# Kernel optimization log

Hardware: AMD Instinct MI355X
Metric: run time of the kernel (lower is better)

Reference implementation:

```python
"""Hybrid parallel-branch backbone for a flow-matching generator over latent tokens.

Runs DEPTH layers of one trunk. Each layer is a single adaLN-modulated mixer sub-layer.
Three softmax token mixers run in parallel on the same normalised input:
  A: grouped-query attention with per-head QK RMS-norm and 2-D axial rotary positions,
  B: multi-head latent attention (low-rank compressed KV, decoupled 2-D rotary key),
  C: differential attention (difference of two softmax maps, learned lambda, per-head subln).
Each branch output is multiplied by its own SiLU gate path, projected to D_MODEL,
merged by per-channel sigmoid gates, and passed through one output projection.
Context tokens are an un-noised prefix that shares all layer weights, is modulated by
c_ctx, and reads only context keys; latent queries read all context keys plus all
latent keys in one softmax.

Inputs:  x (BATCH, SEQ, D_MODEL), c (BATCH, D_MODEL), ctx (BATCH, CTX_LEN, D_MODEL),
         c_ctx (D_MODEL,), per-layer parameters stacked on a leading DEPTH axis.
Output:  latent stream (BATCH, SEQ, D_MODEL).
"""
import math
import jax
import jax.numpy as jnp
from jax import lax
import numpy as np

D_MODEL = 2048
BATCH = 4
SEQ = 4096
DEPTH = 4

GRID_W = 64
CTX_LEN = 256
Q_BLOCK = 128
ROPE_THETA = 10000.0
EPS = 1e-6

HEAD_DIM = 128
BRANCH_WIDTH = 1024
N_BRANCHES = 3
GQA_HEADS = 8
GQA_KV_HEADS = 2
GQA_GROUP = GQA_HEADS // GQA_KV_HEADS
MLA_HEADS = 8
MLA_NOPE = 128
MLA_ROPE = 64
MLA_V = 128
MLA_KV_RANK = 512
DIFF_HEADS = 8
DIFF_QK = 64
DIFF_V = 128

IN_SIZES = (
    GQA_HEADS * HEAD_DIM,
    GQA_KV_HEADS * HEAD_DIM,
    GQA_KV_HEADS * HEAD_DIM,
    MLA_HEADS * (MLA_NOPE + MLA_ROPE),
    MLA_KV_RANK,
    MLA_ROPE,
    DIFF_HEADS * 2 * DIFF_QK,
    DIFF_HEADS * 2 * DIFF_QK,
    DIFF_HEADS * DIFF_V,
    N_BRANCHES * BRANCH_WIDTH,
    N_BRANCHES * D_MODEL,
)
IN_COLS = sum(IN_SIZES)


def rms_norm(x, w):
    x32 = x.astype(jnp.float32)
    y = x32 * lax.rsqrt(jnp.mean(jnp.square(x32), axis=-1, keepdims=True) + EPS)
    return (y * w.astype(jnp.float32)).astype(x.dtype)


def axial_rope_tables(pos_row, pos_col, rot_dim):
    axis_dim = rot_dim // 2
    inv_freq = ROPE_THETA ** (-jnp.arange(0, axis_dim, 2, dtype=jnp.float32) / axis_dim)
    ang_r = pos_row[:, None] * inv_freq
    ang_c = pos_col[:, None] * inv_freq
    ang = jnp.concatenate([ang_r, ang_r, ang_c, ang_c], axis=-1)
    return jnp.cos(ang), jnp.sin(ang)


def rotate_half(x):
    x1, x2 = jnp.split(x, 2, axis=-1)
    return jnp.concatenate([-x2, x1], axis=-1)


def apply_axial_rope(x, tab):
    cos, sin = tab
    shape = (cos.shape[0],) + (1,) * (x.ndim - 3) + (cos.shape[1],)
    cos = cos.reshape(shape).astype(x.dtype)
    sin = sin.reshape(shape).astype(x.dtype)
    xr, xc = jnp.split(x, 2, axis=-1)
    rot = jnp.concatenate([rotate_half(xr), rotate_half(xc)], axis=-1)
    return x * cos + rot * sin


def attn_probs(q, k):
    s = jnp.einsum('bqhgd,bkhd->bhgqk', q.astype(jnp.float32), k.astype(jnp.float32))
    return jax.nn.softmax(s * (q.shape[-1] ** -0.5), axis=-1)


def attn_apply(p, v):
    return jnp.einsum('bhgqk,bkhd->bqhgd', p.astype(v.dtype), v)


def sweep_query_blocks(fn, qs):
    b, n = qs[0].shape[:2]
    nblk = n // Q_BLOCK
    to_blocks = lambda a: jnp.moveaxis(a.reshape((b, nblk, Q_BLOCK) + a.shape[2:]), 1, 0)
    from_blocks = lambda a: jnp.moveaxis(a, 0, 1).reshape((b, n) + a.shape[3:])
    out = lax.map(fn, tuple(to_blocks(q) for q in qs))
    return jax.tree_util.tree_map(from_blocks, out)


def stream_qkv(h, p, tabs):
    b, n, _ = h.shape
    splits = [int(i) for i in np.cumsum(IN_SIZES)[:-1]]
    (gq, gk, gv, mq, mckv, mkr, dq, dk, dv, gate_in, merge_in) = jnp.split(h @ p['w_in'], splits, axis=-1)
    gq = rms_norm(gq.reshape(b, n, GQA_KV_HEADS, GQA_GROUP, HEAD_DIM), p['gqa_q_norm'])
    gk = rms_norm(gk.reshape(b, n, GQA_KV_HEADS, HEAD_DIM), p['gqa_k_norm'])
    gv = gv.reshape(b, n, GQA_KV_HEADS, HEAD_DIM)
    mq = mq.reshape(b, n, MLA_HEADS, 1, MLA_NOPE + MLA_ROPE)
    mq_nope = rms_norm(mq[..., :MLA_NOPE], p['mla_q_nope_norm'])
    mq_rope = rms_norm(mq[..., MLA_NOPE:], p['mla_q_rope_norm'])
    c_kv = rms_norm(mckv, p['mla_kv_norm'])
    mk_nope = rms_norm((c_kv @ p['mla_w_uk']).reshape(b, n, MLA_HEADS, MLA_NOPE), p['mla_k_nope_norm'])
    mv = (c_kv @ p['mla_w_uv']).reshape(b, n, MLA_HEADS, MLA_V)
    mk_rope = rms_norm(mkr, p['mla_k_rope_norm'])[:, :, None, :]
    dq = rms_norm(dq.reshape(b, n, DIFF_HEADS, 2, DIFF_QK), p['diff_q_norm'])
    dk = rms_norm(dk.reshape(b, n, DIFF_HEADS, 2, DIFF_QK), p['diff_k_norm'])
    dv = dv.reshape(b, n, DIFF_HEADS, DIFF_V)
    if tabs is not None:
        gq = apply_axial_rope(gq, tabs[HEAD_DIM])
        gk = apply_axial_rope(gk, tabs[HEAD_DIM])
        mq_rope = apply_axial_rope(mq_rope, tabs[MLA_ROPE])
        mk_rope = apply_axial_rope(mk_rope, tabs[MLA_ROPE])
        dq = apply_axial_rope(dq, tabs[DIFF_QK])
        dk = apply_axial_rope(dk, tabs[DIFF_QK])
    mq = jnp.concatenate([mq_nope, mq_rope], axis=-1)
    mk = jnp.concatenate([mk_nope, jnp.broadcast_to(mk_rope, (b, n, MLA_HEADS, MLA_ROPE))], axis=-1)
    queries = (gq, mq, dq[:, :, :, 0:1, :], dq[:, :, :, 1:2, :])
    kv = (gk, gv, mk, mv, dk[:, :, :, 0, :], dk[:, :, :, 1, :], dv)
    return queries, kv, gate_in, merge_in


def attend_all(queries, kv, lam):
    gq, mq, dq1, dq2 = queries
    gk, gv, mk, mv, dk1, dk2, dv = kv
    o_a = attn_apply(attn_probs(gq, gk), gv)
    o_b = attn_apply(attn_probs(mq, mk), mv)
    o_c = attn_apply(attn_probs(dq1, dk1) - lam * attn_probs(dq2, dk2), dv)
    return o_a, o_b, o_c


def merge_branches(outs, gate_in, merge_in, p, lam_init):
    o_a, o_b, o_c = outs
    b, n = gate_in.shape[:2]
    o_c = rms_norm(o_c.reshape(b, n, DIFF_HEADS, DIFF_V), p['diff_subln']) * (1.0 - lam_init)
    branches = (o_a.reshape(b, n, BRANCH_WIDTH), o_b.reshape(b, n, BRANCH_WIDTH), o_c.reshape(b, n, BRANCH_WIDTH))
    g = jnp.split(jax.nn.silu(gate_in), N_BRANCHES, axis=-1)
    m = jnp.split(jax.nn.sigmoid(merge_in + p['b_merge']), N_BRANCHES, axis=-1)
    y = (m[0] * ((branches[0] * g[0]) @ p['w_br_gqa'])
         + m[1] * ((branches[1] * g[1]) @ p['w_br_mla'])
         + m[2] * ((branches[2] * g[2]) @ p['w_br_diff']))
    return y @ p['w_out']


def setup_inputs(seed: int = 0) -> dict:
    key = jax.random.key(seed)
    ks = jax.random.split(key, 32)
    counter = iter(range(32))

    def nrm(shape, scale):
        return jax.random.normal(ks[next(counter)], shape, jnp.float32) * scale

    def gain(dim):
        return 1.0 + nrm((DEPTH, dim), 0.02)

    L = DEPTH
    return {
        'x': nrm((BATCH, SEQ, D_MODEL), 1.0),
        'c': nrm((BATCH, D_MODEL), 1.0),
        'ctx': nrm((BATCH, CTX_LEN, D_MODEL), 1.0),
        'c_ctx': nrm((D_MODEL,), 1.0),
        'norm_w': gain(D_MODEL),
        'w_ada': nrm((L, D_MODEL, 3 * D_MODEL), 0.5 * D_MODEL ** -0.5),
        'b_ada': nrm((L, 3 * D_MODEL), 0.01),
        'w_in': nrm((L, D_MODEL, IN_COLS), D_MODEL ** -0.5),
        'b_merge': nrm((L, N_BRANCHES * D_MODEL), 0.01),
        'gqa_q_norm': gain(HEAD_DIM),
        'gqa_k_norm': gain(HEAD_DIM),
        'mla_q_nope_norm': gain(MLA_NOPE),
        'mla_q_rope_norm': gain(MLA_ROPE),
        'mla_kv_norm': gain(MLA_KV_RANK),
        'mla_w_uk': nrm((L, MLA_KV_RANK, MLA_HEADS * MLA_NOPE), MLA_KV_RANK ** -0.5),
        'mla_w_uv': nrm((L, MLA_KV_RANK, MLA_HEADS * MLA_V), MLA_KV_RANK ** -0.5),
        'mla_k_nope_norm': gain(MLA_NOPE),
        'mla_k_rope_norm': gain(MLA_ROPE),
        'diff_q_norm': gain(DIFF_QK),
        'diff_k_norm': gain(DIFF_QK),
        'diff_lambda_q1': nrm((L, DIFF_QK), 0.1),
        'diff_lambda_k1': nrm((L, DIFF_QK), 0.1),
        'diff_lambda_q2': nrm((L, DIFF_QK), 0.1),
        'diff_lambda_k2': nrm((L, DIFF_QK), 0.1),
        'diff_subln': gain(DIFF_V),
        'w_br_gqa': nrm((L, BRANCH_WIDTH, D_MODEL), BRANCH_WIDTH ** -0.5),
        'w_br_mla': nrm((L, BRANCH_WIDTH, D_MODEL), BRANCH_WIDTH ** -0.5),
        'w_br_diff': nrm((L, BRANCH_WIDTH, D_MODEL), BRANCH_WIDTH ** -0.5),
        'w_out': nrm((L, D_MODEL, D_MODEL), D_MODEL ** -0.5),
    }


def reference(x, c, ctx, c_ctx, norm_w, w_ada, b_ada, w_in, b_merge,
              gqa_q_norm, gqa_k_norm,
              mla_q_nope_norm, mla_q_rope_norm, mla_kv_norm, mla_w_uk, mla_w_uv,
              mla_k_nope_norm, mla_k_rope_norm,
              diff_q_norm, diff_k_norm, diff_lambda_q1, diff_lambda_k1,
              diff_lambda_q2, diff_lambda_k2, diff_subln,
              w_br_gqa, w_br_mla, w_br_diff, w_out):
    n = x.shape[1]
    rows = n // GRID_W
    pos_row = jnp.repeat(jnp.arange(rows, dtype=jnp.float32), GRID_W)
    pos_col = jnp.tile(jnp.arange(GRID_W, dtype=jnp.float32), rows)
    tabs = {d: axial_rope_tables(pos_row, pos_col, d) for d in (HEAD_DIM, MLA_ROPE, DIFF_QK)}

    silu_c = jax.nn.silu(c)
    silu_cc = jax.nn.silu(c_ctx)
    for l in range(DEPTH):
        p = dict(
            w_in=w_in[l], b_merge=b_merge[l],
            gqa_q_norm=gqa_q_norm[l], gqa_k_norm=gqa_k_norm[l],
            mla_q_nope_norm=mla_q_nope_norm[l], mla_q_rope_norm=mla_q_rope_norm[l],
            mla_kv_norm=mla_kv_norm[l], mla_w_uk=mla_w_uk[l], mla_w_uv=mla_w_uv[l],
            mla_k_nope_norm=mla_k_nope_norm[l], mla_k_rope_norm=mla_k_rope_norm[l],
            diff_q_norm=diff_q_norm[l], diff_k_norm=diff_k_norm[l], diff_subln=diff_subln[l],
            w_br_gqa=w_br_gqa[l], w_br_mla=w_br_mla[l], w_br_diff=w_br_diff[l], w_out=w_out[l],
        )
        shift, scale, gate = jnp.split(silu_c @ w_ada[l] + b_ada[l], 3, axis=-1)
        shift_c, scale_c, gate_c = jnp.split(silu_cc @ w_ada[l] + b_ada[l], 3, axis=-1)
        h_lat = rms_norm(x, norm_w[l]) * (1.0 + scale[:, None, :]) + shift[:, None, :]
        h_ctx = rms_norm(ctx, norm_w[l]) * (1.0 + scale_c) + shift_c

        q_lat, kv_lat, gate_lat, merge_lat = stream_qkv(h_lat, p, tabs)
        q_ctx, kv_ctx, gate_ctx, merge_ctx = stream_qkv(h_ctx, p, None)

        lam_init = 0.8 - 0.6 * math.exp(-0.3 * l)
        lam = (jnp.exp(jnp.sum(diff_lambda_q1[l].astype(jnp.float32) * diff_lambda_k1[l].astype(jnp.float32)))
               - jnp.exp(jnp.sum(diff_lambda_q2[l].astype(jnp.float32) * diff_lambda_k2[l].astype(jnp.float32)))
               + lam_init)

        kv_all = tuple(jnp.concatenate([kc, kl], axis=1) for kc, kl in zip(kv_ctx, kv_lat))
        o_lat = sweep_query_blocks(lambda qb: attend_all(qb, kv_all, lam), q_lat)
        out_lat = merge_branches(o_lat, gate_lat, merge_lat, p, lam_init)
        if l < DEPTH - 1:
            o_ctx = attend_all(q_ctx, kv_ctx, lam)
            out_ctx = merge_branches(o_ctx, gate_ctx, merge_ctx, p, lam_init)
            ctx = ctx + gate_c * out_ctx
        x = x + gate[:, None, :] * out_lat
    return x
```

## Files before the change

kernel.hip:

```cpp
#include <hip/hip_runtime.h>
#include <hip/hip_cooperative_groups.h>
#include <cstdio>
#include <cstdint>
namespace cg = cooperative_groups;

#ifndef MK_MASK
#define MK_MASK 127
#endif
#ifndef MK_ATYPE
#define MK_ATYPE 7
#endif
#ifndef MK_G1T
#define MK_G1T 127
#endif
#ifndef ATT_SD_A
#define ATT_SD_A 2
#endif
#ifndef ATT_SD_B
#define ATT_SD_B 1
#endif
#ifndef ATT_SD_C
#define ATT_SD_C 2
#endif
#ifndef ATT_DBL_B
// ... 403 lines not shown
    }
    __device__ __forceinline__ void operator()(const f32x4 (&acc)[2][2][4][2], const Unit& u, int wr, int wc, int fr, int fq, int wid) const {
#pragma unroll
        for (int ai = 0; ai < 2; ++ai)
#pragma unroll
            for (int m = 0; m < 4; ++m) {
                const size_t row = (size_t)u.pm * 256 + ai * 128 + wr * 64 + m * 16 + fr;
#pragma unroll
                for (int bj = 0; bj < 2; ++bj) {
                    const int col = u.pn * 256 + bj * 128 + 32 * wc + 8 * fq;
                    const u32x4 a = *(const u32x4*)(MRG + row * 6144 + 4096 + col);
                    f32x4 v0 = acc[ai][bj][m][0], v1 = acc[ai][bj][m][1];
                    v0[0] *= bf2f(a[0] & 0xffffu); v0[1] *= bf2f(a[0] >> 16); v0[2] *= bf2f(a[1] & 0xffffu); v0[3] *= bf2f(a[1] >> 16);
                    v1[0] *= bf2f(a[2] & 0xffffu); v1[1] *= bf2f(a[2] >> 16); v1[2] *= bf2f(a[3] & 0xffffu); v1[3] *= bf2f(a[3] >> 16);
                    store8(Y + row * 2048 + col, v0, v1);
                }
                __builtin_amdgcn_sched_barrier(0);
            }
    }
};

struct EpiOut {
    static constexpr bool MID = false;
    const float *xsrc, *csrc; float *xdst, *cdst; const float* mod;
    __device__ __forceinline__ void operator()(const f32x4 (&acc)[2][2][4][2], const Unit& u, int wr, int wc, int fr, int fq, int wid) const {
        const int pm = u.pm; const bool lat = pm < 64;
        const int mi = lat ? (pm >> 4) : 4;
        const float* src = lat ? xsrc : csrc - (size_t)MLAT * DM; float* dst = lat ? xdst : cdst - (size_t)MLAT * DM;
        const float* g = mod + mi * 6144 + 4096;
#pragma unroll
        for (int bj = 0; bj < 2; ++bj) {
            const int col = u.pn * 256 + bj * 128 + 32 * wc + 8 * fq;
            const f32x4 g0 = *(const f32x4*)(g + col), g1 = *(const f32x4*)(g + col + 4);
#pragma unroll
            for (int ai = 0; ai < 2; ++ai)
#pragma unroll
                for (int m = 0; m < 4; ++m) {
                    const size_t row = (size_t)pm * 256 + ai * 128 + wr * 64 + m * 16 + fr;
                    const f32x4 x0 = *(const f32x4*)(src + row * DM + col), x1 = *(const f32x4*)(src + row * DM + col + 4);
                    *(f32x4*)(dst + row * DM + col) = x0 + g0 * acc[ai][bj][m][0];
                    *(f32x4*)(dst + row * DM + col + 4) = x1 + g1 * acc[ai][bj][m][1];
                    __builtin_amdgcn_sched_barrier(0);
                }
        }
    }
};

namespace att {
#define SBAR() __builtin_amdgcn_sched_barrier(0)
__device__ __forceinline__ int crow(int r, int hi) { return (r & 3) + 8 * (r >> 2) + 4 * hi; }
template <int RB> __device__ __forceinline__ int kswz(int row, int colB) { const int x = (RB == 256) ? (row & 15) : ((row >> 1) & 7); return row * RB + (colB ^ (x << 4)); }
__device__ __forceinline__ int v_st(int k, int c) { const int kk = (k & ~0xC) | ((k & 4) << 1) | ((k & 8) >> 1); return ((kk >> 3) * 4 + (c >> 5)) * 512 + ((kk & 7) * 32 + (c & 31)) * 2; }
__device__ __forceinline__ int v_rd_base(int lane) { return ((lane & 3) << 3) | (((lane >> 2) & 3) << 6) | (((lane >> 4) & 1) << 5) | (((lane >> 5) & 1) << 8); }
constexpr int v_rd_off(int d0, int ks, int half) { return d0 * 512 + ks * 4096 + half * 2048; }
template <int OFF> __device__ __forceinline__ s16x4 tr_read(unsigned vb) {
    s16x4 r; asm volatile("ds_read_b64_tr_b16 %0, %1 offset:%2" : "=&v"(r) : "v"(vb), "i"(OFF) : "memory"); return r;
}
template <int D0> __device__ __forceinline__ void pv_one(f32x16& od, unsigned vb, bf16x8 pa0, bf16x8 pa1, bf16x8 pa2, bf16x8 pa3) {
    const s16x4 l0 = tr_read<v_rd_off(D0, 0, 0)>(vb), h0 = tr_read<v_rd_off(D0, 0, 1)>(vb), l1 = tr_read<v_rd_off(D0, 1, 0)>(vb), h1 = tr_read<v_rd_off(D0, 1, 1)>(vb);
    const s16x4 l2 = tr_read<v_rd_off(D0, 2, 0)>(vb), h2 = tr_read<v_rd_off(D0, 2, 1)>(vb), l3 = tr_read<v_rd_off(D0, 3, 0)>(vb), h3 = tr_read<v_rd_off(D0, 3, 1)>(vb);
    asm volatile("s_waitcnt lgkmcnt(0)" ::: "memory"); SBAR();
#define PK(L, H) (bf16x8){L[0], L[1], L[2], L[3], H[0], H[1], H[2], H[3]}
    od = __builtin_amdgcn_mfma_f32_32x32x16_bf16(pa0, PK(l0, h0), od, 0, 0, 0);
    od = __builtin_amdgcn_mfma_f32_32x32x16_bf16(pa1, PK(l1, h1), od, 0, 0, 0);
    od = __builtin_amdgcn_mfma_f32_32x32x16_bf16(pa2, PK(l2, h2), od, 0, 0, 0);
    od = __builtin_amdgcn_mfma_f32_32x32x16_bf16(pa3, PK(l3, h3), od, 0, 0, 0);
#undef PK
}
__device__ __forceinline__ void pv_d0(f32x16 (&o)[4], unsigned vb, bf16x8 pa0, bf16x8 pa1, bf16x8 pa2, bf16x8 pa3) {
    pv_one<0>(o[0], vb, pa0, pa1, pa2, pa3); pv_one<1>(o[1], vb, pa0, pa1, pa2, pa3); pv_one<2>(o[2], vb, pa0, pa1, pa2, pa3); pv_one<3>(o[3], vb, pa0, pa1, pa2, pa3);
}
__device__ __forceinline__ void partialSM(f32x16& p0, f32x16& p1) {
#pragma unroll
    for (int r = 0; r < 16; ++r) p0[r] = __builtin_amdgcn_exp2f(p0[r]);
}
__device__ __forceinline__ void finishSM(f32x16& p0, f32x16& p1, float& l_reg, bf16x8& pa0, bf16x8& pa1, bf16x8& pa2, bf16x8& pa3) {
#pragma unroll
    for (int r = 0; r < 16; ++r) p1[r] = __builtin_amdgcn_exp2f(p1[r]);
    float ps = 0;
#pragma unroll
    for (int r = 0; r < 16; ++r) ps += p0[r];
#pragma unroll
    for (int r = 0; r < 16; ++r) ps += p1[r];
    { auto rr = __builtin_amdgcn_permlane32_swap(__float_as_uint(ps), __float_as_uint(ps), false, false);
      ps = __uint_as_float(rr[0]) + __uint_as_float(rr[1]); }
    l_reg += ps;
#define PK4(P, BASE, OUT) do { unsigned a0 = cvt_pk_bf16(P[BASE + 0], P[BASE + 1]), a1 = cvt_pk_bf16(P[BASE + 2], P[BASE + 3]);   \
    unsigned b0 = cvt_pk_bf16(P[BASE + 4], P[BASE + 5]), b1 = cvt_pk_bf16(P[BASE + 6], P[BASE + 7]);                              \
    auto r0 = __builtin_amdgcn_permlane32_swap(a0, b0, false, false); auto r1 = __builtin_amdgcn_permlane32_swap(a1, b1, false, false); \
    u32x4 w = {r0[0], r1[0], r0[1], r1[1]}; OUT = *reinterpret_cast<bf16x8*>(&w); } while (0)
    PK4(p0, 0, pa0); PK4(p0, 8, pa1); PK4(p1, 0, pa2); PK4(p1, 8, pa3);
#undef PK4
}
template <int DQK>
__device__ __forceinline__ void qkt(f32x16& p0, f32x16& p1, const LAS char* Ks, const bf16x8 (&qr)[DQK / 16], int r32, int hi, float nMB) {
    constexpr int RB = DQK * 2;
#pragma unroll
    for (int r = 0; r < 16; ++r) { p0[r] = nMB; p1[r] = nMB; }
#pragma unroll
    for (int d0 = 0; d0 < DQK / 16; ++d0) { const int cb = (d0 * 16 + hi * 8) * 2;
        const bf16x8 b0 = *(const LAS bf16x8*)(Ks + kswz<RB>(r32, cb));
        const bf16x8 b1 = *(const LAS bf16x8*)(Ks + kswz<RB>(32 + r32, cb));
        p0 = __builtin_amdgcn_mfma_f32_32x32x16_bf16(b0, qr[d0], p0, 0, 0, 0);
        p1 = __builtin_amdgcn_mfma_f32_32x32x16_bf16(b1, qr[d0], p1, 0, 0, 0);
        if (QKT_GRP > 0 && (d0 % QKT_GRP) == QKT_GRP - 1 && d0 + 1 < DQK / 16) SBAR(); }
}
constexpr int V_BYTES = 64 * 128 * 2, K_OFF = 3 * V_BYTES, K_STRIDE = 64 * 192 * 2, LI_OFF = K_OFF + 3 * K_STRIDE;

template <int DQK, bool DOUBLE>
__device__ __forceinline__ void attn_pass(const bf16_t* __restrict__ Q, int ldq, const bf16_t* __restrict__ Kg, int ldk, const bf16_t* __restrict__ Vg, int ldv,
                                          int rowc, int rowl, int NT, float nMB, f32x16 (&o)[4], float& l_reg, LAS char* lds, int tid) {
    constexpr int RB = DQK * 2, NCH = DQK / 8, NLD = NCH / 8;
    const int wid = __builtin_amdgcn_readfirstlane(tid >> 6), lane = tid & 63, r32 = lane & 31, hi = lane >> 5;
    LAS char* V_lds = lds; LAS char* K_lds = lds + K_OFF;
    bf16x8 qr[DQK / 16];
    { const bf16_t* Qw = Q + (size_t)(wid * 32 + r32) * ldq + hi * 8;
#pragma unroll
      for (int d0 = 0; d0 < DQK / 16; ++d0) qr[d0] = *(const bf16x8*)(Qw + d0 * 16); }
#pragma unroll
    for (int d = 0; d < 4; ++d) o[d] = f32x16{};
    l_reg = 0.f;
    int vrow[2], vcol[2], krow[NLD], kcol[NLD];
#pragma unroll
    for (int i = 0; i < 2; ++i) { const int q = tid + 512 * i, sub = q >> 5, within = q & 31, kk = (sub >> 2) * 8 + (within >> 2);
        vrow[i] = (kk & ~0xC) | ((kk & 4) << 1) | ((kk & 8) >> 1); vcol[i] = (sub & 3) * 32 + (within & 3) * 8; }
#pragma unroll
    for (int i = 0; i < NLD; ++i) { const int q = tid + 512 * i, row = q / NCH, chp = q % NCH; const int x = (RB == 256) ? (row & 15) : ((row >> 1) & 7);
        krow[i] = row; kcol[i] = (chp ^ x) * 8; }
    const unsigned vb0 = (unsigned)(uintptr_t)V_lds + v_rd_base(lane);
#define KROW0(j) ((j) < 4 ? rowc + 64 * (j) : rowl + 64 * ((j) - 4))
#define DMA(j, b) do { const size_t _r0 = (size_t)KROW0(j); \
    _Pragma("unroll") for (int _i = 0; _i < 2; ++_i) __builtin_amdgcn_global_load_lds((const unsigned*)(Vg + (_r0 + vrow[_i]) * ldv + vcol[_i]), (LAS unsigned*)(V_lds + (b) * V_BYTES + wid * 1024 + _i * 8192), 16, 0, 0); \
    _Pragma("unroll") for (int _i = 0; _i < NLD; ++_i) __builtin_amdgcn_global_load_lds((const unsigned*)(Kg + (_r0 + krow[_i]) * ldk + kcol[_i]), (LAS unsigned*)(K_lds + (b) * K_STRIDE + wid * 1024 + _i * 8192), 16, 0, 0); } while (0)
#define VMW0() asm volatile("s_waitcnt vmcnt(0)" ::: "memory")
    bf16x8 pa0, pa1, pa2, pa3;
    __syncthreads();
    DMA(0, 0); DMA(1, 1); VMW0(); __syncthreads();
    if constexpr (!DOUBLE) {
        f32x16 p0, p1;
        DMA(2, 2);
        int bc = 0, bn = 1, bf = 2;
        for (int j = 0; j < NT; ++j) {
            SBAR(); qkt<DQK>(p0, p1, K_lds + bc * K_STRIDE, qr, r32, hi, nMB);
            partialSM(p0, p1); finishSM(p0, p1, l_reg, pa0, pa1, pa2, pa3); SBAR();
            pv_d0(o, vb0 + bc * V_BYTES, pa0, pa1, pa2, pa3);
            if (j + 1 < NT) { VMW0(); __syncthreads(); if (j + 3 < NT) DMA(j + 3, bc); }
            { const int _t = bc; bc = bn; bn = bf; bf = _t; }
        }
    } else {
    f32x16 pA0, pA1, pB0, pB1;
    qkt<DQK>(pA0, pA1, K_lds, qr, r32, hi, nMB); partialSM(pA0, pA1);
    DMA(2, 2);
    int bp = 0, bc = 1, bn = 2;
#define STEP(j, PC0, PC1, PP0, PP1) do { \
        SBAR(); qkt<DQK>(PC0, PC1, K_lds + bc * K_STRIDE, qr, r32, hi, nMB); \
        finishSM(PP0, PP1, l_reg, pa0, pa1, pa2, pa3); SBAR(); \
        pv_d0(o, vb0 + bp * V_BYTES, pa0, pa1, pa2, pa3); partialSM(PC0, PC1); \
        if ((j) + 1 < NT) { VMW0(); __syncthreads(); if ((j) + 2 < NT) DMA((j) + 2, bp); } \
        { const int _t = bp; bp = bc; bc = bn; bn = _t; } } while (0)
    for (int j = 1; j < NT; j += 2) {
        STEP(j, pB0, pB1, pA0, pA1);
        if (j + 1 < NT) STEP(j + 1, pA0, pA1, pB0, pB1);
    }
    finishSM(pB0, pB1, l_reg, pa0, pa1, pa2, pa3); SBAR();
    pv_d0(o, vb0 + bp * V_BYTES, pa0, pa1, pa2, pa3);
    }
#undef KROW0
#undef DMA
#undef VMW0
#undef STEP
}
__device__ __forceinline__ void row_recip(float l_reg, float (&rli)[16], LAS float* li, int r32, int hi) {
    if (hi == 0) li[r32] = l_reg;
    asm volatile("s_waitcnt lgkmcnt(0)" ::: "memory");
#pragma unroll
    for (int r = 0; r < 16; ++r) rli[r] = __builtin_amdgcn_rcpf(li[crow(r, hi)]);
    asm volatile("s_waitcnt lgkmcnt(0)" ::: "memory");
}
}

struct AttnBufs { const bf16_t *QA, *KA, *VA, *QB, *KB, *VB, *QC, *KC, *VC, *GATE; bf16_t* BR; float* SCR; const float* lamv; const float* subln; float lam_init; };

template <bool SUBLN>
__device__ __forceinline__ void attn_out(const AttnBufs& T, f32x16 (&o)[4], int type, int h, size_t orow0, LAS char* lds, int wid, int lane, int r32, int hi) {
    __syncthreads();
    LAS float* stg = (LAS float*)(lds + wid * 16896);
#pragma unroll
    for (int d0 = 0; d0 < 4; ++d0)
#pragma unroll
        for (int r = 0; r < 16; ++r) stg[att::crow(r, hi) * 132 + d0 * 32 + r32] = o[d0][r];
    asm volatile("s_waitcnt lgkmcnt(0)" ::: "memory");
    const int rr = lane >> 5, c4 = (lane & 31) * 4;
    const int col = type * 1024 + h * 128 + c4;
    f32x4 wsub = {1.f, 1.f, 1.f, 1.f};
    if (SUBLN) { wsub = *(const f32x4*)(T.subln + c4) * (1.f - T.lam_init); }
    const bf16_t* gp = T.GATE + (orow0 + rr) * 3072 + col; bf16_t* op = T.BR + (orow0 + rr) * 3072 + col;
#pragma unroll 4
    for (int i = 0; i < 16; ++i) {
        f32x4 v = *(const LAS f32x4*)(stg + (2 * i + rr) * 132 + c4);
        const u32x2 gg = *(const u32x2*)(gp + (size_t)i * 2 * 3072);
        if (SUBLN) {
            float s = (v[0] * v[0] + v[1] * v[1]) + (v[2] * v[2] + v[3] * v[3]);
            s += __shfl_xor(s, 1); s += __shfl_xor(s, 2); s += __shfl_xor(s, 4); s += __shfl_xor(s, 8); s += __shfl_xor(s, 16);
            v = v * (rsqrtf(s * (1.f / 128.f) + EPS)) * wsub;
        }
        u32x2 w; w.x = cvt_pk_bf16(v[0] * bf2f(gg.x & 0xffffu), v[1] * bf2f(gg.x >> 16)); w.y = cvt_pk_bf16(v[2] * bf2f(gg.y & 0xffffu), v[3] * bf2f(gg.y >> 16));
        *(u32x2*)(op + (size_t)i * 2 * 3072) = w;
    }
}

__device__ __forceinline__ void attn_item(const AttnBufs& T, int type, int b, int h, int qrow0, int NT, LAS char* lds, int tid_) {
    asm volatile("" : "+v"(tid_));
    const int tid = tid_, wid = __builtin_amdgcn_readfirstlane(tid >> 6), lane = tid & 63, r32 = lane & 31, hi = lane >> 5;
    const int rowc = MLAT + b * CTXL, rowl = b * SEQ;
    LAS float* li = (LAS float*)(lds + att::LI_OFF) + wid * 64;
    constexpr float LOG2E = 1.4426950408889634f;
    const size_t orow0 = (size_t)qrow0 + wid * 32;
    if (type == 0 && (MK_ATYPE & 1)) {
        f32x16 o[4]; float l_reg; float rli[16];
        att::attn_pass<128, ATT_DBL>(T.QA + (size_t)qrow0 * 1024 + h * 128, 1024, T.KA + (h >> 2) * 128, 256, T.VA + (h >> 2) * 128, 256, rowc, rowl, NT,
                            T.lamv[1], o, l_reg, lds, tid);
        att::row_recip(l_reg, rli, li, r32, hi);
#pragma unroll
        for (int d0 = 0; d0 < 4; ++d0)
#pragma unroll
            for (int r = 0; r < 16; ++r) o[d0][r] *= rli[r];
        attn_out<false>(T, o, 0, h, orow0, lds, wid, lane, r32, hi);
    } else if (type == 1 && (MK_ATYPE & 2)) {
        f32x16 o[4]; float l_reg; float rli[16];
        att::attn_pass<192, false>(T.QB + (size_t)qrow0 * 1536 + h * 192, 1536, T.KB + h * 192, 1536, T.VB + h * 128, 1024, rowc, rowl, NT,
                            T.lamv[2], o, l_reg, lds, tid);
        att::row_recip(l_reg, rli, li, r32, hi);
#pragma unroll
        for (int d0 = 0; d0 < 4; ++d0)
#pragma unroll
            for (int r = 0; r < 16; ++r) o[d0][r] *= rli[r];
        attn_out<false>(T, o, 1, h, orow0, lds, wid, lane, r32, hi);
    } else if (MK_ATYPE & 4) {
        f32x16 o[4]; float l_reg; float rli[16];
        att::attn_pass<64, ATT_DBL>(T.QC + (size_t)qrow0 * 1024 + h * 128, 1024, T.KC + h * 128, 1024, T.VC + h * 128, 1024, rowc, rowl, NT,
                           T.lamv[3], o, l_reg, lds, tid);
        att::row_recip(l_reg, rli, li, r32, hi);
        f32x4* scr = (f32x4*)(T.SCR + ((size_t)blockIdx.x * 512 + tid) * 64);
#pragma unroll
        for (int d0 = 0; d0 < 4; ++d0)
#pragma unroll
            for (int q = 0; q < 4; ++q) scr[d0 * 4 + q] = (f32x4){o[d0][q * 4] * rli[q * 4], o[d0][q * 4 + 1] * rli[q * 4 + 1], o[d0][q * 4 + 2] * rli[q * 4 + 2], o[d0][q * 4 + 3] * rli[q * 4 + 3]};
        att::attn_pass<64, ATT_DBL>(T.QC + (size_t)qrow0 * 1024 + h * 128 + 64, 1024, T.KC + h * 128 + 64, 1024, T.VC + h * 128, 1024, rowc, rowl, NT,
                           T.lamv[3], o, l_reg, lds, tid);
        att::row_recip(l_reg, rli, li, r32, hi);
        const float lam = T.lamv[0];
#pragma unroll
        for (int d0 = 0; d0 < 4; ++d0)
#pragma unroll
            for (int q = 0; q < 4; ++q) { const f32x4 a = scr[d0 * 4 + q];
// ... 67 lines not shown
        sum = 0u; cnt = 0u; mine = 0u;
#pragma unroll
        for (unsigned j = 0; j < 16; ++j) { const unsigned c = xb_ld(&bar[XB_XCNT(j)]); sum += c; cnt += (c > 0u) ? 1u : 0u; mine = (j == x) ? c : mine; }
        if (sum == G) break;
        __builtin_amdgcn_s_sleep(1);
        if ((++sp & 255u) == 0u) { if (xb_ld(&bar[XB_TMO])) break; if (sp > XB_SPIN_CAP) { atomicAdd(&bar[XB_TMO], 1u); break; } }
    }
    nloc = mine > 0u ? mine : 1u; nx = cnt > 0u ? cnt : 1u;
}

__device__ __forceinline__ void xcd_barrier(const XcdBarrier& b) {
    asm volatile("s_waitcnt vmcnt(0)" ::: "memory");
    __syncthreads();
    if (threadIdx.x == 0) {
        unsigned* bar = b.bar;
        __builtin_amdgcn_s_waitcnt(0);
        unsigned nloc = b.st[0], nx = b.st[1];
        if (nloc == 0u) { xcd_barrier_complete(bar, b.x, nloc, nx); b.st[0] = nloc; b.st[1] = nx; }
        const unsigned old = xb_add(&bar[XB_XSUB(b.x)], 1u);
        const unsigned gen = old / nloc;
        if (old + 1u == (gen + 1u) * nloc) {
            __builtin_amdgcn_fence(__ATOMIC_RELEASE, "agent");
            asm volatile("s_waitcnt vmcnt(0)" ::: "memory");
            const unsigned og = xb_add(&bar[XB_TOP], 1u);
            const unsigned tg = og / nx;
            if (og + 1u == (tg + 1u) * nx) xb_add(&bar[XB_TOPGEN], 1u);
            else XB_SPIN(xb_ld(&bar[XB_TOPGEN]) == tg, bar);
            __builtin_amdgcn_fence(__ATOMIC_ACQUIRE, "agent");
            xb_add(&bar[XB_XGEN(b.x)], 1u);
            asm volatile("s_waitcnt vmcnt(0)" ::: "memory");
        } else {
            XB_SPIN(xb_ld(&bar[XB_XGEN(b.x)]) == gen, bar);
            __builtin_amdgcn_fence(__ATOMIC_ACQUIRE, "agent");
            asm volatile("s_waitcnt vmcnt(0)" ::: "memory");
        }
    }
    __syncthreads();
}

__device__ __forceinline__ void p1_row(int row, const float* __restrict__ xsrc, const float* __restrict__ csrc, const float* __restrict__ modl, const float* __restrict__ nw,
                                       bf16_t* __restrict__ H, int lane) {
    const bool lat = row < MLAT; const int mi = lat ? (row >> 12) : 4;
    const f32x4* xr = (const f32x4*)(lat ? xsrc + (size_t)row * DM : csrc + (size_t)(row - MLAT) * DM) + lane;
    f32x4 v[8]; float s = 0.f;
#pragma unroll
    for (int j = 0; j < 8; ++j) { v[j] = xr[64 * j]; s += (v[j][0] * v[j][0] + v[j][1] * v[j][1]) + (v[j][2] * v[j][2] + v[j][3] * v[j][3]); }
    const float rinv = rsqrtf(wave_sum(s) * (1.f / DM) + EPS);
    const f32x4* sh = (const f32x4*)(modl + mi * 6144) + lane; const f32x4* scl = (const f32x4*)(modl + mi * 6144 + DM) + lane; const f32x4* nwp = (const f32x4*)nw + lane;
    u32x2* o8 = (u32x2*)(H + (size_t)row * DM) + lane;
#pragma unroll
    for (int j = 0; j < 8; ++j) { const f32x4 y = v[j] * rinv * nwp[64 * j] * (scl[64 * j] + 1.f) + sh[64 * j];
        u32x2 w; w.x = cvt_pk_bf16(y[0], y[1]); w.y = cvt_pk_bf16(y[2], y[3]); o8[64 * j] = w; }
}

__device__ __forceinline__ void p1_row2(int rowA, int rowB, const float* __restrict__ xsrc, const float* __restrict__ csrc, const float* __restrict__ modl,
                                        const float* __restrict__ nw, bf16_t* __restrict__ H, int lane) {
    if (rowB < 0) { p1_row(rowA, xsrc, csrc, modl, nw, H, lane); return; }
    const bool latA = rowA < MLAT, latB = rowB < MLAT; const int miA = latA ? (rowA >> 12) : 4, miB = latB ? (rowB >> 12) : 4;
    const f32x4* xa = (const f32x4*)(latA ? xsrc + (size_t)rowA * DM : csrc + (size_t)(rowA - MLAT) * DM) + lane;
    const f32x4* xb = (const f32x4*)(latB ? xsrc + (size_t)rowB * DM : csrc + (size_t)(rowB - MLAT) * DM) + lane;
    f32x4 va[8], vb[8]; float sa = 0.f, sb = 0.f;
#pragma unroll
    for (int j = 0; j < 8; ++j) { va[j] = xa[64 * j]; vb[j] = xb[64 * j]; }
#pragma unroll
    for (int j = 0; j < 8; ++j) { sa += (va[j][0] * va[j][0] + va[j][1] * va[j][1]) + (va[j][2] * va[j][2] + va[j][3] * va[j][3]);
                                  sb += (vb[j][0] * vb[j][0] + vb[j][1] * vb[j][1]) + (vb[j][2] * vb[j][2] + vb[j][3] * vb[j][3]); }
    const float ra = rsqrtf(wave_sum(sa) * (1.f / DM) + EPS), rb = rsqrtf(wave_sum(sb) * (1.f / DM) + EPS);
    const f32x4* nwp = (const f32x4*)nw + lane;
    const f32x4* sha = (const f32x4*)(modl + miA * 6144) + lane; const f32x4* sca = (const f32x4*)(modl + miA * 6144 + DM) + lane;
    const f32x4* shb = (const f32x4*)(modl + miB * 6144) + lane; const f32x4* scb = (const f32x4*)(modl + miB * 6144 + DM) + lane;
    u32x2* oa = (u32x2*)(H + (size_t)rowA * DM) + lane; u32x2* ob = (u32x2*)(H + (size_t)rowB * DM) + lane;
#pragma unroll
    for (int j = 0; j < 8; ++j) { const f32x4 w4 = nwp[64 * j];
        const f32x4 ya = va[j] * ra * w4 * (sca[64 * j] + 1.f) + sha[64 * j], yb = vb[j] * rb * w4 * (scb[64 * j] + 1.f) + shb[64 * j];
        u32x2 wa, wb; wa.x = cvt_pk_bf16(ya[0], ya[1]); wa.y = cvt_pk_bf16(ya[2], ya[3]); wb.x = cvt_pk_bf16(yb[0], yb[1]); wb.y = cvt_pk_bf16(yb[2], yb[3]);
        oa[64 * j] = wa; ob[64 * j] = wb; }
}

struct Args { const float* in[29]; float* out; unsigned char* ws; int ph_lo, ph_hi, coop, pad; };

__global__ void __launch_bounds__(512, 2) mega_fwd(Args args) {
    extern __shared__ __attribute__((aligned(16))) unsigned char lds_raw[];
    LAS unsigned char* lds = (LAS unsigned char*)lds_raw;
    const int G = gridDim.x, bx = blockIdx.x;
    const int vcu = (G % 8 == 0) ? (bx % 8) * (G / 8) + bx / 8 : bx;
    unsigned char* ws = args.ws;
    float* MOD = (float*)(ws + WS_MOD);
    float* TC64 = (float*)(ws + WS_TC64); float* TS64 = (float*)(ws + WS_TS64); float* TC128 = (float*)(ws + WS_TC128); float* TS128 = (float*)(ws + WS_TS128);
    float* LAM = (float*)(ws + WS_LAM);
    bf16_t* WIN = (bf16_t*)(ws + WS_WIN); bf16_t* WUP = (bf16_t*)(ws + WS_WUP); bf16_t* WBR = (bf16_t*)(ws + WS_WBR); bf16_t* WOUT = (bf16_t*)(ws + WS_WOUT);
    bf16_t* H = (bf16_t*)(ws + WS_H); bf16_t* QA = (bf16_t*)(ws + WS_QA); bf16_t* KA = (bf16_t*)(ws + WS_KA); bf16_t* VA = (bf16_t*)(ws + WS_VA);
    bf16_t* QB = (bf16_t*)(ws + WS_QB); bf16_t* KB = (bf16_t*)(ws + WS_KB); bf16_t* CKV = (bf16_t*)(ws + WS_CKV); bf16_t* VB = (bf16_t*)(ws + WS_VB);
    bf16_t* QC = (bf16_t*)(ws + WS_QC); bf16_t* KC = (bf16_t*)(ws + WS_KC); bf16_t* VC = (bf16_t*)(ws + WS_VC);
    bf16_t* GATE = (bf16_t*)(ws + WS_GATE); bf16_t* MRG = (bf16_t*)(ws + WS_MRG); bf16_t* BR = (bf16_t*)(ws + WS_BR); bf16_t* Y = (bf16_t*)(ws + WS_Y);
    float* SS = (float*)(ws + WS_SS); float* CTXW = (float*)(ws + WS_CTXW); float* SCR = (float*)(ws + WS_SCR);
    LAS float* xch = (LAS float*)(lds + XCH_OFF);
    volatile LAS unsigned* bst = (volatile LAS unsigned*)(lds + XCH_OFF + 4096);
    if (threadIdx.x < 2) bst[threadIdx.x] = 0u;
    __syncthreads();
    XcdBarrier bar = xcd_barrier_post((unsigned*)(ws + WS_BAR), bst);

    for (int ph = args.ph_lo; ph < args.ph_hi; ++ph) {
        int tid = threadIdx.x; asm volatile("" : "+v"(tid));
        const int lane = tid & 63, wave = __builtin_amdgcn_readfirstlane(tid >> 6);
        if (ph == 0 && (MK_MASK & 1)) {
            {
                LAS float* sc = (LAS float*)lds;
                LAS float* red = (LAS float*)(lds + 65536);
                for (int i = tid; i < 5 * DM; i += 512) { const float v = i < 4 * DM ? args.in[1][i] : args.in[3][i - 4 * DM]; sc[i] = silu_f(v); }
                __syncthreads();
                for (int it = bx; it < DEPTH * 96; it += G) {
                    const int l = it / 96, n0 = (it % 96) * 64;
                    const float* W = args.in[5] + (size_t)l * DM * 6144 + n0 + lane;
                    float a0 = 0.f, a1 = 0.f, a2 = 0.f, a3 = 0.f, a4 = 0.f;
                    const int kb = wave * 256;
#pragma unroll 8
                    for (int k = 0; k < 256; ++k) { const float wv = W[(size_t)(kb + k) * 6144];
                        a0 += sc[kb + k] * wv; a1 += sc[DM + kb + k] * wv; a2 += sc[2 * DM + kb + k] * wv; a3 += sc[3 * DM + kb + k] * wv; a4 += sc[4 * DM + kb + k] * wv; }
                    red[(wave * 5 + 0) * 64 + lane] = a0; red[(wave * 5 + 1) * 64 + lane] = a1; red[(wave * 5 + 2) * 64 + lane] = a2; red[(wave * 5 + 3) * 64 + lane] = a3; red[(wave * 5 + 4) * 64 + lane] = a4;
                    __syncthreads();
                    if (tid < 320) { const int i = tid >> 6; float s = 0.f;
                        for (int w8 = 0; w8 < 8; ++w8) s += red[(w8 * 5 + i) * 64 + lane];
                        MOD[((size_t)l * 5 + i) * 6144 + n0 + lane] = s + args.in[6][(size_t)l * 6144 + n0 + lane]; }
                    __syncthreads();
                }
            }
            if (bx == 1 % G) {
                for (int i = tid; i < 64 * 16; i += 512) { const int pos = i >> 4, f = i & 15; const float ang = (float)pos * INVF32[f]; float s, c; sincos_d((double)ang, s, c); TC64[i] = c; TS64[i] = s; }
                for (int i = tid; i < 64 * 32; i += 512) { const int pos = i >> 5, f = i & 31; const float ang = (float)pos * INVF64[f]; float s, c; sincos_d((double)ang, s, c); TC128[i] = c; TS128[i] = s; }
            }
            if (bx == 2 % G && tid < DEPTH) {
                const int l = tid;
                float s1 = 0.f, s2 = 0.f;
                for (int i = 0; i < 64; ++i) { s1 += args.in[20][l * 64 + i] * args.in[21][l * 64 + i]; s2 += args.in[22][l * 64 + i] * args.in[23][l * 64 + i]; }
                const float lam_init = 0.8f - 0.6f * expf(-0.3f * (float)l);
                LAM[l * 4 + 0] = expf(s1) - expf(s2) + lam_init;
                const float mAq = absmax_n(args.in[9] + l * 128, 128), mAk = absmax_n(args.in[10] + l * 128, 128);
                const float mBqn = absmax_n(args.in[11] + l * 128, 128), mBqr = absmax_n(args.in[12] + l * 64, 64), mBkn = absmax_n(args.in[16] + l * 128, 128), mBkr = absmax_n(args.in[17] + l * 64, 64);
                const float mCq = absmax_n(args.in[18] + l * 64, 64), mCk = absmax_n(args.in[19] + l * 64, 64);
                const float L2E = 1.4426950408889634f;
                LAM[l * 4 + 1] = -(sqrtf(128.f) * mAq * mAk) * L2E;
                LAM[l * 4 + 2] = -(sqrtf(128.f * mBqn * mBqn + 64.f * mBqr * mBqr) * sqrtf(128.f * mBkn * mBkn + 64.f * mBkr * mBkr) * 0.07216878364870323f) * L2E;
                LAM[l * 4 + 3] = -(8.f * mCq * mCk) * L2E;
            }
            __syncthreads();
            {
                LAS float* scr = (LAS float*)(lds + wave * 16640);
                const int gw = vcu * 8 + wave, NGW = G * 8;
                constexpr int I_IN = 32 * (NIN / 64), I_UP = 8 * 32, I_BR = 3 * 16 * 32, I_OUT = 32 * 32, I_L = I_IN + I_UP + I_BR + I_OUT;
                const int n4 = (lane & 15) * 4;
                for (int it = gw; it < DEPTH * I_L; it += NGW) {
                    const int l = it / I_L; int r = it % I_L;
                    if (r < I_IN) { const int nb = r % (NIN / 64), kb = r / (NIN / 64); const int n0 = nb * 64;
                        transpose_item(args.in[7] + (size_t)l * DM * INC, INC, kb * 64, in_src_col(n0 + n4), nullptr, WIN + (size_t)l * NIN * DM, DM, n0, 0, scr, lane); continue; }
                    r -= I_IN;
                    if (r < I_UP) { const int nb = r % 32, kb = r / 32; const int n0 = nb * 64; const int sc_ = up_src_col(n0 + n4);
                        const float* W = (sc_ < 1024 ? args.in[14] : args.in[15]) + (size_t)l * 512 * 1024;
                        transpose_item(W, 1024, kb * 64, sc_ & 1023, args.in[13] + l * 512, WUP + (size_t)l * 2048 * 512, 512, n0, 0, scr, lane); continue; }
                    r -= I_UP;
                    if (r < I_BR) { const int br = r / (16 * 32), r2 = r % (16 * 32); const int nb = r2 % 32, kb = r2 / 32; const int n0 = nb * 64;
                        transpose_item(args.in[25 + br] + (size_t)l * 1024 * DM, DM, kb * 64, n0 + n4, nullptr, WBR + (size_t)l * 2048 * 3072, 3072, n0, br * 1024, scr, lane); continue; }
                    r -= I_BR;
                    { const int nb = r % 32, kb = r / 32; const int n0 = nb * 64;
                      transpose_item(args.in[28] + (size_t)l * DM * DM, DM, kb * 64, n0 + n4, nullptr, WOUT + (size_t)l * DM * DM, DM, n0, 0, scr, lane); }
                }
            }
        } else {
            const int l = (ph == 1) ? 0 : (ph - 2) / 3, st_ = (ph == 1) ? 0 : 1 + (ph - 2) % 3, st = (st_ >= 2) ? st_ + 1 : st_;
            const float* xsrc = (l == 0) ? args.in[0] : args.out;
            const float* csrc = (l == 0) ? args.in[2] : CTXW;
            const float* modl = MOD + (size_t)l * 5 * 6144;
            const int Mrows = (l == DEPTH - 1) ? MLAT : MTOT;
            if (st == 0 && (MK_MASK & 2)) {
                const float* nw = args.in[4] + (size_t)l * DM;
                for (int row = bx * 8 + wave; row < MTOT; row += G * 16) { const int rb = row + G * 8; p1_row2(row, rb < MTOT ? rb : -1, xsrc, csrc, modl, nw, H, lane); }
            } else if (st == 1 && (MK_MASK & 4)) {
                pg8::Gemm g{H, WIN + (size_t)l * NIN * DM, MTOT, NIN, DM}; pg8::StaticOrder S; S.init(MTOT, NIN, G, bx);
                EpiIn E{QA, KA, VA, QB, KB, CKV, QC, KC, VC, GATE, MRG, SS,
                        args.in[9] + l * 128, args.in[10] + l * 128, args.in[11] + l * 128, args.in[12] + l * 64, args.in[17] + l * 64, args.in[18] + l * 64, args.in[19] + l * 64,
                        args.in[8] + (size_t)l * 6144, TC64, TS64, TC128, TS128, xch};
                pg8::gemm_phase<EpiIn>(lds, g, S, E, tid);
            } else if (st == 3 && (MK_MASK & 16)) {
                unsigned* UPC = (unsigned*)(ws + WS_CNT) + (size_t)(2 * DEPTH * 68 + l) * 64;
                const bool merged = (G == 256) && args.coop;
                {
                    pg8::Gemm g{CKV, WUP + (size_t)l * 2048 * 512, MTOT, 2048, 512}; pg8::StaticOrder S; S.init(MTOT, 2048, G, bx);
                    EpiUp E{KB, VB, SS, args.in[16] + l * 128, xch};
                    pg8::gemm_phase<EpiUp>(lds, g, S, E, tid);
                    if (merged) {
                        if (threadIdx.x == 0) {
                            __builtin_amdgcn_fence(__ATOMIC_RELEASE, "agent");
                            asm volatile("s_waitcnt vmcnt(0)" ::: "memory");
                            pg8::Unit u; unsigned n = 0; for (int i = 0; S.next(i, u); ++i) ++n;
                            __hip_atomic_fetch_add(UPC, n, __ATOMIC_RELAXED, __HIP_MEMORY_SCOPE_AGENT);
                        }
                    } else if (args.coop) xcd_barrier(bar);
                }
                AttnBufs T{QA, KA, VA, QB, KB, VB, QC, KC, VC, GATE, BR, SCR, LAM + l * 4, args.in[24] + l * 128, 0.8f - 0.6f * expf(-0.3f * (float)l)};
                const int nctx = (l < DEPTH - 1) ? 96 : 0;
                for (int k = 0;; ++k) {
                    int type, b, h, qrow0, NT;
                    if (G == 256) {
                        if (k == 4 && merged) {
                            if (threadIdx.x == 0) { unsigned sp = 0;
                                while (__hip_atomic_load(UPC, __ATOMIC_RELAXED, __HIP_MEMORY_SCOPE_AGENT) < 544u) { __builtin_amdgcn_s_sleep(1); if (++sp > (1u << 22)) break; }
                                __builtin_amdgcn_fence(__ATOMIC_ACQUIRE, "agent");
                                asm volatile("s_waitcnt vmcnt(0)" ::: "memory"); }
                            __syncthreads();
                        }
                        if (k < 6) { const int id = (k & 1) * 256 + vcu; type = (k < 2) ? 0 : (k < 4 ? 2 : 1); b = id >> 7; h = (id >> 4) & 7; qrow0 = b * SEQ + (id & 15) * 256; NT = 68; }
                        else if (k == 6 && bx < nctx) { type = bx >> 5; b = (bx >> 3) & 3; h = bx & 7; qrow0 = MLAT + b * CTXL; NT = 4; }
                        else break;
                    } else {
                        const int it = bx + k * G; if (it >= 1536 + nctx) break;
                        if (it < 1536) { const int id = it & 511; type = it >> 9; b = id >> 7; h = (id >> 4) & 7; qrow0 = b * SEQ + (id & 15) * 256; NT = 68; }
                        else { const int c = it - 1536; type = c >> 5; b = (c >> 3) & 3; h = c & 7; qrow0 = MLAT + b * CTXL; NT = 4; }
                    }
                    attn_item(T, type, b, h, qrow0, NT, (LAS char*)lds, tid);
                }
                __syncthreads();
            } else {
                unsigned* CNT = (unsigned*)(ws + WS_CNT) + (size_t)l * 68 * 64;
                const bool merged = (G == 256) && args.coop;
                const bool ctxl = l < DEPTH - 1;
                pg8::Gemm g3{BR, WBR + (size_t)l * 2048 * 3072, Mrows, 2048, 3072}; EpiBr E3{MRG, Y};
                pg8::Gemm g4{Y, WOUT + (size_t)l * DM * DM, Mrows, DM, DM}; EpiOut E4{xsrc, csrc, args.out, CTXW, modl};
                for (int part = 0; part < 2; ++part) {
                    pg8::StaticOrder S;
                    if (!merged) { if (part) break; S.init(Mrows, 2048, G, bx); }
                    else if (part == 0) S.init(MLAT, 2048, G, bx);
                    else { if (!(ctxl && bx < 32)) break; S.init_one(64 + (bx >> 3), bx & 7); }
                    { int t2 = threadIdx.x; asm volatile("" : "+v"(t2)); pg8::gemm_phase<EpiBr>(lds, g3, S, E3, t2); }
                    if (merged && threadIdx.x == 0) {
                        __builtin_amdgcn_fence(__ATOMIC_RELEASE, "agent");
                        asm volatile("s_waitcnt vmcnt(0)" ::: "memory");
                        pg8::Unit u; for (int i = 0; S.next(i, u); ++i) __hip_atomic_fetch_add(&CNT[u.pm * 64], 1u, __ATOMIC_RELAXED, __HIP_MEMORY_SCOPE_AGENT);
                    }
                }
                if (!merged && args.coop) xcd_barrier(bar);
                for (int part = 0; part < 2; ++part) {
                    pg8::StaticOrder S;
                    if (!merged) { if (part) break; S.init(Mrows, DM, G, bx); }
                    else if (part == 0) S.init(MLAT, DM, G, bx);
                    else { if (!(ctxl && bx >= 32 && bx < 64)) break; S.init_one(64 + ((bx - 32) >> 3), bx & 7); }
                    if (merged) {
                        if (threadIdx.x == 0) {
                            pg8::Unit u;
                            for (int i = 0; S.next(i, u); ++i) { unsigned sp = 0;
                                while (__hip_atomic_load(&CNT[u.pm * 64], __ATOMIC_RELAXED, __HIP_MEMORY_SCOPE_AGENT) < 8u) { __builtin_amdgcn_s_sleep(1); if (++sp > (1u << 22)) break; } }
                            __builtin_amdgcn_fence(__ATOMIC_ACQUIRE, "agent");
                            asm volatile("s_waitcnt vmcnt(0)" ::: "memory");
                        }
                        __syncthreads();
                    }
                    { int t2 = threadIdx.x; asm volatile("" : "+v"(t2)); pg8::gemm_phase<EpiOut>(lds, g4, S, E4, t2); }
                    if (merged && ctxl && threadIdx.x == 0) {
                        __builtin_amdgcn_fence(__ATOMIC_RELEASE, "agent");
                        asm volatile("s_waitcnt vmcnt(0)" ::: "memory");
                        pg8::Unit u; for (int i = 0; S.next(i, u); ++i) __hip_atomic_fetch_add(&CNT[(DEPTH * 68 + u.pm) * 64], 1u, __ATOMIC_RELAXED, __HIP_MEMORY_SCOPE_AGENT);
                    }
                }
                if (l < DEPTH - 1) {
                    const float* nw1 = args.in[4] + (size_t)(l + 1) * DM; const float* mod1 = MOD + (size_t)(l + 1) * 5 * 6144;
                    int t3 = threadIdx.x; asm volatile("" : "+v"(t3));
                    const int lane3 = t3 & 63, wave3 = __builtin_amdgcn_readfirstlane(t3 >> 6);
                    if (merged) {
                        const int r0 = 68 * bx;
                        if (threadIdx.x == 0) {
                            for (int pm = r0 >> 8; pm <= (r0 + 67) >> 8; ++pm) { unsigned sp = 0;
                                while (__hip_atomic_load(&CNT[(DEPTH * 68 + pm) * 64], __ATOMIC_RELAXED, __HIP_MEMORY_SCOPE_AGENT) < 8u) { __builtin_amdgcn_s_sleep(1); if (++sp > (1u << 22)) break; } }
                            __builtin_amdgcn_fence(__ATOMIC_ACQUIRE, "agent");
                            asm volatile("s_waitcnt vmcnt(0)" ::: "memory");
                        }
                        __syncthreads();
                        for (int row = r0 + wave3; row < r0 + 68; row += 16) { const int rb = row + 8; p1_row2(row, rb < r0 + 68 ? rb : -1, args.out, CTXW, mod1, nw1, H, lane3); }
                    } else {
// ... 42 lines not shown
```

Before: 11.36 ms.

## Simplify attention softmax packing, precompute K LDS addresses, defer row-sum reduction

Drops the permlane32 swaps from the P-to-bf16 packing by loading V rows in natural order, so the PV operand permutation moves into the V layout. The cross-half row-sum reduction now runs once in row_recip instead of every tile. Swizzled K LDS addresses are precomputed per lane and the optional intra-QK^T barriers are removed. The counter increment uses a closed-form tile count instead of iterating the scheduler, and bx is pinned to a scalar register. It trades some extra registers for fewer ALU and permute ops in the inner attention loop, and correctness depends on the new V row order matching the P register layout.

```diff
diff --git a/kernel.hip b/kernel.hip
--- a/kernel.hip
+++ b/kernel.hip
@@ -509,28 +509,24 @@
     for (int r = 0; r < 16; ++r) ps += p0[r];
 #pragma unroll
     for (int r = 0; r < 16; ++r) ps += p1[r];
-    { auto rr = __builtin_amdgcn_permlane32_swap(__float_as_uint(ps), __float_as_uint(ps), false, false);
-      ps = __uint_as_float(rr[0]) + __uint_as_float(rr[1]); }
     l_reg += ps;
-#define PK4(P, BASE, OUT) do { unsigned a0 = cvt_pk_bf16(P[BASE + 0], P[BASE + 1]), a1 = cvt_pk_bf16(P[BASE + 2], P[BASE + 3]);   \
-    unsigned b0 = cvt_pk_bf16(P[BASE + 4], P[BASE + 5]), b1 = cvt_pk_bf16(P[BASE + 6], P[BASE + 7]);                              \
-    auto r0 = __builtin_amdgcn_permlane32_swap(a0, b0, false, false); auto r1 = __builtin_amdgcn_permlane32_swap(a1, b1, false, false); \
-    u32x4 w = {r0[0], r1[0], r0[1], r1[1]}; OUT = *reinterpret_cast<bf16x8*>(&w); } while (0)
-    PK4(p0, 0, pa0); PK4(p0, 8, pa1); PK4(p1, 0, pa2); PK4(p1, 8, pa3);
-#undef PK4
+#define PK8(P, BASE, OUT) do { u32x4 w = {cvt_pk_bf16(P[BASE + 0], P[BASE + 1]), cvt_pk_bf16(P[BASE + 2], P[BASE + 3]), cvt_pk_bf16(P[BASE + 4], P[BASE + 5]), cvt_pk_bf16(P[BASE + 6], P[BASE + 7])}; \
+    OUT = *reinterpret_cast<bf16x8*>(&w); } while (0)
+    PK8(p0, 0, pa0); PK8(p0, 8, pa1); PK8(p1, 0, pa2); PK8(p1, 8, pa3);
+#undef PK8
 }
 template <int DQK>
-__device__ __forceinline__ void qkt(f32x16& p0, f32x16& p1, const LAS char* Ks, const bf16x8 (&qr)[DQK / 16], int r32, int hi, float nMB) {
-    constexpr int RB = DQK * 2;
+__device__ __forceinline__ void qkt(f32x16& p0, f32x16& p1, const LAS char* Ks, const bf16x8 (&qr)[DQK / 16], const int (&ka)[8], float nMB) {
+    constexpr int RB = DQK * 2, NA = (RB == 256) ? 8 : 4;
 #pragma unroll
     for (int r = 0; r < 16; ++r) { p0[r] = nMB; p1[r] = nMB; }
 #pragma unroll
-    for (int d0 = 0; d0 < DQK / 16; ++d0) { const int cb = (d0 * 16 + hi * 8) * 2;
-        const bf16x8 b0 = *(const LAS bf16x8*)(Ks + kswz<RB>(r32, cb));
-        const bf16x8 b1 = *(const LAS bf16x8*)(Ks + kswz<RB>(32 + r32, cb));
+    for (int d0 = 0; d0 < DQK / 16; ++d0) {
+        const LAS char* a = Ks + ka[d0 % NA] + (d0 / NA) * (NA * 32);
+        const bf16x8 b0 = *(const LAS bf16x8*)(a);
+        const bf16x8 b1 = *(const LAS bf16x8*)(a + 32 * RB);
         p0 = __builtin_amdgcn_mfma_f32_32x32x16_bf16(b0, qr[d0], p0, 0, 0, 0);
-        p1 = __builtin_amdgcn_mfma_f32_32x32x16_bf16(b1, qr[d0], p1, 0, 0, 0);
-        if (QKT_GRP > 0 && (d0 % QKT_GRP) == QKT_GRP - 1 && d0 + 1 < DQK / 16) SBAR(); }
+        p1 = __builtin_amdgcn_mfma_f32_32x32x16_bf16(b1, qr[d0], p1, 0, 0, 0); }
 }
 constexpr int V_BYTES = 64 * 128 * 2, K_OFF = 3 * V_BYTES, K_STRIDE = 64 * 192 * 2, LI_OFF = K_OFF + 3 * K_STRIDE;
 
@@ -550,11 +546,14 @@
     int vrow[2], vcol[2], krow[NLD], kcol[NLD];
 #pragma unroll
     for (int i = 0; i < 2; ++i) { const int q = tid + 512 * i, sub = q >> 5, within = q & 31, kk = (sub >> 2) * 8 + (within >> 2);
-        vrow[i] = (kk & ~0xC) | ((kk & 4) << 1) | ((kk & 8) >> 1); vcol[i] = (sub & 3) * 32 + (within & 3) * 8; }
+        vrow[i] = kk; vcol[i] = (sub & 3) * 32 + (within & 3) * 8; }
 #pragma unroll
     for (int i = 0; i < NLD; ++i) { const int q = tid + 512 * i, row = q / NCH, chp = q % NCH; const int x = (RB == 256) ? (row & 15) : ((row >> 1) & 7);
         krow[i] = row; kcol[i] = (chp ^ x) * 8; }
     const unsigned vb0 = (unsigned)(uintptr_t)V_lds + v_rd_base(lane);
+    int ka[8];
+#pragma unroll
+    for (int q = 0; q < 8; ++q) ka[q] = kswz<RB>(r32, q * 32 + hi * 16);
 #define KROW0(j) ((j) < 4 ? rowc + 64 * (j) : rowl + 64 * ((j) - 4))
 #define DMA(j, b) do { const size_t _r0 = (size_t)KROW0(j); \
     _Pragma("unroll") for (int _i = 0; _i < 2; ++_i) __builtin_amdgcn_global_load_lds((const unsigned*)(Vg + (_r0 + vrow[_i]) * ldv + vcol[_i]), (LAS unsigned*)(V_lds + (b) * V_BYTES + wid * 1024 + _i * 8192), 16, 0, 0); \
@@ -568,7 +567,7 @@
         DMA(2, 2);
         int bc = 0, bn = 1, bf = 2;
         for (int j = 0; j < NT; ++j) {
-            SBAR(); qkt<DQK>(p0, p1, K_lds + bc * K_STRIDE, qr, r32, hi, nMB);
+            SBAR(); qkt<DQK>(p0, p1, K_lds + bc * K_STRIDE, qr, ka, nMB);
             partialSM(p0, p1); finishSM(p0, p1, l_reg, pa0, pa1, pa2, pa3); SBAR();
             pv_d0(o, vb0 + bc * V_BYTES, pa0, pa1, pa2, pa3);
             if (j + 1 < NT) { VMW0(); __syncthreads(); if (j + 3 < NT) DMA(j + 3, bc); }
@@ -576,11 +575,11 @@
         }
     } else {
     f32x16 pA0, pA1, pB0, pB1;
-    qkt<DQK>(pA0, pA1, K_lds, qr, r32, hi, nMB); partialSM(pA0, pA1);
+    qkt<DQK>(pA0, pA1, K_lds, qr, ka, nMB); partialSM(pA0, pA1);
     DMA(2, 2);
     int bp = 0, bc = 1, bn = 2;
 #define STEP(j, PC0, PC1, PP0, PP1) do { \
-        SBAR(); qkt<DQK>(PC0, PC1, K_lds + bc * K_STRIDE, qr, r32, hi, nMB); \
+        SBAR(); qkt<DQK>(PC0, PC1, K_lds + bc * K_STRIDE, qr, ka, nMB); \
         finishSM(PP0, PP1, l_reg, pa0, pa1, pa2, pa3); SBAR(); \
         pv_d0(o, vb0 + bp * V_BYTES, pa0, pa1, pa2, pa3); partialSM(PC0, PC1); \
         if ((j) + 1 < NT) { VMW0(); __syncthreads(); if ((j) + 2 < NT) DMA((j) + 2, bp); } \
@@ -598,6 +597,8 @@
 #undef STEP
 }
 __device__ __forceinline__ void row_recip(float l_reg, float (&rli)[16], LAS float* li, int r32, int hi) {
+    { auto rr = __builtin_amdgcn_permlane32_swap(__float_as_uint(l_reg), __float_as_uint(l_reg), false, false);
+      l_reg = __uint_as_float(rr[0]) + __uint_as_float(rr[1]); }
     if (hi == 0) li[r32] = l_reg;
     asm volatile("s_waitcnt lgkmcnt(0)" ::: "memory");
 #pragma unroll
@@ -831,8 +832,7 @@
 __global__ void __launch_bounds__(512, 2) mega_fwd(Args args) {
     extern __shared__ __attribute__((aligned(16))) unsigned char lds_raw[];
     LAS unsigned char* lds = (LAS unsigned char*)lds_raw;
-    const int G = gridDim.x, bx = blockIdx.x;
-    const int vcu = (G % 8 == 0) ? (bx % 8) * (G / 8) + bx / 8 : bx;
+    const int G = gridDim.x;
     unsigned char* ws = args.ws;
     float* MOD = (float*)(ws + WS_MOD);
     float* TC64 = (float*)(ws + WS_TC64); float* TS64 = (float*)(ws + WS_TS64); float* TC128 = (float*)(ws + WS_TC128); float* TS128 = (float*)(ws + WS_TS128);
@@ -850,6 +850,8 @@
     XcdBarrier bar = xcd_barrier_post((unsigned*)(ws + WS_BAR), bst);
 
     for (int ph = args.ph_lo; ph < args.ph_hi; ++ph) {
+        int bx = blockIdx.x; asm volatile("" : "+s"(bx));
+        const int vcu = (G % 8 == 0) ? (bx % 8) * (G / 8) + bx / 8 : bx;
         int tid = threadIdx.x; asm volatile("" : "+v"(tid));
         const int lane = tid & 63, wave = __builtin_amdgcn_readfirstlane(tid >> 6);
         if (ph == 0 && (MK_MASK & 1)) {
@@ -940,7 +942,7 @@
                         if (threadIdx.x == 0) {
                             __builtin_amdgcn_fence(__ATOMIC_RELEASE, "agent");
                             asm volatile("s_waitcnt vmcnt(0)" ::: "memory");
-                            pg8::Unit u; unsigned n = 0; for (int i = 0; S.next(i, u); ++i) ++n;
+                            const unsigned n = (bx < 544) ? (unsigned)((544 - 1 - bx) / G + 1) : 0u;
                             __hip_atomic_fetch_add(UPC, n, __ATOMIC_RELAXED, __HIP_MEMORY_SCOPE_AGENT);
                         }
                     } else if (args.coop) xcd_barrier(bar);
```

After: 11.25 ms. No clear change (-1.0%).
